# Performance work log

Measured on AMD Instinct MI355X. Metric: run time of the kernel, lower is better.

## Reference

```python
"""One inference step of a 1-layer hybrid streaming encoder (Griffin-style parallel branches).

Layer (per layer l < DEPTH):
  xn = RMSNorm(x)
  [x_rnn | x_pool | gate_logits] = xn @ w_in        (one combined input projection)
  branch A: causal depthwise conv (width 4) -> RG-LRU (block-diagonal gates, per-token scan)
  branch B: multi-scale causal trailing-mean pooling (windows 2,4,8,16 on 4 channel groups),
            minus the token, per-group linear map, per-channel scale
  merged = sigmoid(g_A) * (A @ w_br_lru) + sigmoid(g_B) * (B @ w_br_pool)
  x = x + merged @ w_out
  x = x + ConvFFN(RMSNorm(x))    (up-projection -> causal depthwise conv width 3 -> GeGLU -> down)
final RMSNorm.

Inputs:
  x_prompt (BATCH, SEQ, D_MODEL)           first SEQ frames of new streams (positions 0..SEQ-1)
  x_sample (DEC_BATCH, DEC_SEQ, D_MODEL)   next frames of running streams (positions PAST_LEN..)
  state_lru_h    (DEPTH, DEC_BATCH, D_RNN)                 RG-LRU hidden state
  state_lru_conv (DEPTH, DEC_BATCH, LRU_CONV-1, D_RNN)     last 3 RG-LRU conv input rows
  state_pool     (DEPTH, DEC_BATCH, POOL_HIST, D_POOL)     last 15 pooling input rows
  state_ffn_conv (DEPTH, DEC_BATCH, FFN_CONV-1, 2*D_FF)    last 2 up-projected FFN rows
  followed by the weights (leading DEPTH axis per layer, norm_final shared).
Output tuple:
  (y_prompt (BATCH, SEQ, D_MODEL), y_sample (DEC_BATCH, DEC_SEQ, D_MODEL),
   new_lru_h_prompt (DEPTH, BATCH, D_RNN), new_lru_conv_prompt (DEPTH, BATCH, 3, D_RNN),
   new_pool_prompt (DEPTH, BATCH, 15, D_POOL), new_ffn_conv_prompt (DEPTH, BATCH, 2, 2*D_FF),
   new_lru_h_sample (DEPTH, DEC_BATCH, D_RNN), new_lru_conv_sample (DEPTH, DEC_BATCH, 3, D_RNN),
   new_pool_sample (DEPTH, DEC_BATCH, 15, D_POOL), new_ffn_conv_sample (DEPTH, DEC_BATCH, 2, 2*D_FF))
"""
import jax, jax.numpy as jnp
from jax import lax

D_MODEL = 1024
BATCH = 8
SEQ = 4096
DEPTH = 1
DEC_BATCH = 16
DEC_SEQ = 16
PAST_LEN = 2048

D_RNN = D_MODEL
N_LRU_BLOCKS = 16
LRU_BLOCK = D_RNN // N_LRU_BLOCKS
LRU_CONV = 4
LRU_C = 8.0
D_POOL = D_MODEL
POOL_WINDOWS = (2, 4, 8, 16)
N_POOL_GROUPS = len(POOL_WINDOWS)
POOL_GROUP = D_POOL // N_POOL_GROUPS
POOL_HIST = max(POOL_WINDOWS) - 1
N_BRANCH = 2
D_IN = D_RNN + D_POOL + N_BRANCH * D_MODEL
D_FF = 3 * D_MODEL
FFN_CONV = 3
EPS = 1e-6


def rmsnorm(x, g):
    xf = x.astype(jnp.float32)
    y = xf * lax.rsqrt(jnp.mean(xf * xf, axis=-1, keepdims=True) + EPS)
    return (y * g.astype(jnp.float32)).astype(x.dtype)


def causal_dwconv(x, prev, w, b):
    width = w.shape[0]
    t_len = x.shape[1]
    buf = jnp.concatenate([prev.astype(x.dtype), x], axis=1)
    y = buf[:, 0:t_len] * w[0]
    for k in range(1, width):
        y = y + buf[:, k:k + t_len] * w[k]
    return y + b, buf[:, -(width - 1):]


def rg_lru(u, h0, w_a, b_a, w_x, b_x, lam):
    bsz, t_len, _ = u.shape
    ub = u.reshape(bsz, t_len, N_LRU_BLOCKS, LRU_BLOCK)
    r = jax.nn.sigmoid(jnp.einsum('btnc,ncd->btnd', ub, w_a).reshape(bsz, t_len, D_RNN) + b_a)
    i = jax.nn.sigmoid(jnp.einsum('btnc,ncd->btnd', ub, w_x).reshape(bsz, t_len, D_RNN) + b_x)
    log_a = (-LRU_C * r.astype(jnp.float32)) * jax.nn.softplus(-lam.astype(jnp.float32))
    a = jnp.exp(log_a)
    mult = jnp.sqrt(-jnp.expm1(2.0 * log_a))
    b = mult * (i * u).astype(jnp.float32)
    b = b.at[:, 0].add(a[:, 0] * h0.astype(jnp.float32))

    def combine(left, right):
        a1, b1 = left
        a2, b2 = right
        return a1 * a2, a2 * b1 + b2

    _, h = lax.associative_scan(combine, (a, b), axis=1)
    return h.astype(u.dtype), h[:, -1]


def multiscale_pool(p, prev, offset, w_pool, scale):
    bsz, t_len, _ = p.shape
    buf = jnp.concatenate([prev.astype(p.dtype), p], axis=1)
    buf_f = buf.astype(jnp.float32)
    cs = jnp.concatenate([jnp.zeros((bsz, 1, D_POOL), jnp.float32), jnp.cumsum(buf_f, axis=1)], axis=1)
    end = cs[:, POOL_HIST + 1:]
    pos = offset + jnp.arange(t_len)
    outs = []
    for g, w in enumerate(POOL_WINDOWS):
        sl = slice(g * POOL_GROUP, (g + 1) * POOL_GROUP)
        start = POOL_HIST + 1 - w
        s = end[..., sl] - cs[:, start:start + t_len, sl]
        cnt = jnp.minimum(pos + 1, w).astype(jnp.float32)[None, :, None]
        outs.append(s / cnt)
    pooled = (jnp.concatenate(outs, axis=-1) - p.astype(jnp.float32)).astype(p.dtype)
    pooled = pooled.reshape(bsz, t_len, N_POOL_GROUPS, POOL_GROUP)
    y = jnp.einsum('btgc,gcd->btgd', pooled, w_pool).reshape(bsz, t_len, D_POOL) * scale
    return y, buf[:, -POOL_HIST:]


def conv_ffn(xn, prev, w_up, w_conv, b_conv, w_down):
    h = xn @ w_up
    h, new_buf = causal_dwconv(h, prev, w_conv, b_conv)
    g, v = h[..., :D_FF], h[..., D_FF:]
    return (jax.nn.gelu(g) * v) @ w_down, new_buf


def trunk_layer(x, h0, lru_buf, pool_buf, ffn_buf, offset,
                norm_mix, w_in, conv_lru_w, conv_lru_b, w_ra, b_ra, w_ix, b_ix, lru_lambda,
                w_pool, pool_scale, w_br_lru, w_br_pool, w_out,
                norm_ffn, w_up, conv_ffn_w, conv_ffn_b, w_down):
    bsz, t_len, _ = x.shape
    xn = rmsnorm(x, norm_mix)
    z = xn @ w_in
    x_rnn = z[..., :D_RNN]
    x_pool = z[..., D_RNN:D_RNN + D_POOL]
    gate_logits = z[..., D_RNN + D_POOL:].reshape(bsz, t_len, N_BRANCH, D_MODEL)
    u, new_lru_buf = causal_dwconv(x_rnn, lru_buf, conv_lru_w, conv_lru_b)
    h, h_last = rg_lru(u, h0, w_ra, b_ra, w_ix, b_ix, lru_lambda)
    pp, new_pool_buf = multiscale_pool(x_pool, pool_buf, offset, w_pool, pool_scale)
    gates = jax.nn.sigmoid(gate_logits)
    merged = gates[:, :, 0] * (h @ w_br_lru) + gates[:, :, 1] * (pp @ w_br_pool)
    x = x + merged @ w_out
    f, new_ffn_buf = conv_ffn(rmsnorm(x, norm_ffn), ffn_buf, w_up, conv_ffn_w, conv_ffn_b, w_down)
    x = x + f
    return x, h_last, new_lru_buf, new_pool_buf, new_ffn_buf


def run_stack(x, st_h, st_lru, st_pool, st_ffn, offset, layer_w, norm_final):
    hs, lrus, pools, ffns = [], [], [], []
    for l in range(DEPTH):
        x, h_last, lb, pb, fb = trunk_layer(x, st_h[l], st_lru[l], st_pool[l], st_ffn[l], offset,
                                           *[w[l] for w in layer_w])
        hs.append(h_last)
        lrus.append(lb)
        pools.append(pb)
        ffns.append(fb)
    return (rmsnorm(x, norm_final), jnp.stack(hs), jnp.stack(lrus), jnp.stack(pools), jnp.stack(ffns))


def setup_inputs(seed: int = 0) -> dict:
    key = jax.random.key(seed)
    ks = jax.random.split(key, 32)

    def nrm(k, shape, scale):
        return jax.random.normal(k, shape, jnp.float32) * scale

    u_lam = jax.random.uniform(ks[12], (DEPTH, D_RNN), jnp.float32, 0.9, 0.999)
    return {
        'x_prompt': nrm(ks[0], (BATCH, SEQ, D_MODEL), 1.0),
        'x_sample': nrm(ks[1], (DEC_BATCH, DEC_SEQ, D_MODEL), 1.0),
        'state_lru_h': nrm(ks[2], (DEPTH, DEC_BATCH, D_RNN), 0.5),
        'state_lru_conv': nrm(ks[3], (DEPTH, DEC_BATCH, LRU_CONV - 1, D_RNN), 1.0),
        'state_pool': nrm(ks[4], (DEPTH, DEC_BATCH, POOL_HIST, D_POOL), 1.0),
        'state_ffn_conv': nrm(ks[5], (DEPTH, DEC_BATCH, FFN_CONV - 1, 2 * D_FF), 1.0),
        'norm_mix': 1.0 + nrm(ks[6], (DEPTH, D_MODEL), 0.02),
        'w_in': nrm(ks[7], (DEPTH, D_MODEL, D_IN), D_MODEL ** -0.5),
        'conv_lru_w': nrm(ks[8], (DEPTH, LRU_CONV, D_RNN), 0.5),
        'conv_lru_b': nrm(ks[9], (DEPTH, D_RNN), 0.02),
        'w_ra': nrm(ks[10], (DEPTH, N_LRU_BLOCKS, LRU_BLOCK, LRU_BLOCK), LRU_BLOCK ** -0.5),
        'b_ra': nrm(ks[11], (DEPTH, D_RNN), 0.02),
        'w_ix': nrm(ks[13], (DEPTH, N_LRU_BLOCKS, LRU_BLOCK, LRU_BLOCK), LRU_BLOCK ** -0.5),
        'b_ix': nrm(ks[14], (DEPTH, D_RNN), 0.02),
        'lru_lambda': jnp.log(u_lam) - jnp.log1p(-u_lam),
        'w_pool': nrm(ks[15], (DEPTH, N_POOL_GROUPS, POOL_GROUP, POOL_GROUP), POOL_GROUP ** -0.5),
        'pool_scale': 1.0 + nrm(ks[16], (DEPTH, D_POOL), 0.02),
        'w_br_lru': nrm(ks[17], (DEPTH, D_RNN, D_MODEL), D_RNN ** -0.5),
        'w_br_pool': nrm(ks[18], (DEPTH, D_POOL, D_MODEL), D_POOL ** -0.5),
        'w_out': nrm(ks[19], (DEPTH, D_MODEL, D_MODEL), D_MODEL ** -0.5),
        'norm_ffn': 1.0 + nrm(ks[20], (DEPTH, D_MODEL), 0.02),
        'w_up': nrm(ks[21], (DEPTH, D_MODEL, 2 * D_FF), D_MODEL ** -0.5),
        'conv_ffn_w': nrm(ks[22], (DEPTH, FFN_CONV, 2 * D_FF), 0.5),
        'conv_ffn_b': nrm(ks[23], (DEPTH, 2 * D_FF), 0.02),
        'w_down': nrm(ks[24], (DEPTH, D_FF, D_MODEL), D_FF ** -0.5),
        'norm_final': 1.0 + nrm(ks[25], (D_MODEL,), 0.02),
    }


def reference(x_prompt, x_sample, state_lru_h, state_lru_conv, state_pool, state_ffn_conv,
              norm_mix, w_in, conv_lru_w, conv_lru_b, w_ra, b_ra, w_ix, b_ix, lru_lambda,
              w_pool, pool_scale, w_br_lru, w_br_pool, w_out,
              norm_ffn, w_up, conv_ffn_w, conv_ffn_b, w_down, norm_final):
    layer_w = (norm_mix, w_in, conv_lru_w, conv_lru_b, w_ra, b_ra, w_ix, b_ix, lru_lambda,
               w_pool, pool_scale, w_br_lru, w_br_pool, w_out,
               norm_ffn, w_up, conv_ffn_w, conv_ffn_b, w_down)
    dt = x_prompt.dtype
    p_h0 = jnp.zeros((DEPTH, BATCH, D_RNN), jnp.float32)
    p_lru0 = jnp.zeros((DEPTH, BATCH, LRU_CONV - 1, D_RNN), dt)
    p_pool0 = jnp.zeros((DEPTH, BATCH, POOL_HIST, D_POOL), dt)
    p_ffn0 = jnp.zeros((DEPTH, BATCH, FFN_CONV - 1, 2 * D_FF), dt)
    y_prompt, p_h, p_lru, p_pool, p_ffn = run_stack(x_prompt, p_h0, p_lru0, p_pool0, p_ffn0, 0,
                                                    layer_w, norm_final)
    y_sample, s_h, s_lru, s_pool, s_ffn = run_stack(x_sample, state_lru_h, state_lru_conv, state_pool,
                                                    state_ffn_conv, PAST_LEN, layer_w, norm_final)
    return (y_prompt, y_sample, p_h, p_lru, p_pool, p_ffn, s_h, s_lru, s_pool, s_ffn)
```

## Files before the change

### kernel.hip

```cpp
#include <hip/hip_runtime.h>
#include <cstdio>
#include <cstdint>
#define MK_ONE_LAUNCH 1
namespace pg8 {
#define PG8_LAS __attribute__((address_space(3)))
typedef unsigned short bf16_t;
typedef short bf16x8 __attribute__((ext_vector_type(8)));
typedef float f32x4 __attribute__((ext_vector_type(4)));
typedef unsigned u32x4 __attribute__((ext_vector_type(4)));
typedef unsigned u32x2 __attribute__((ext_vector_type(2)));
constexpr int BM = 256, BK = 64, HALF = 128, HTB = HALF * BK * 2  , STAGE_BYTES = 8 * HTB, NXCD = 8, WGM = 8;

__host__ __device__ __forceinline__ int lds_byte(int r, int c) { const int st = (r >> 4) * 2 + (c >> 5), rr = r & 15, cc = c & 31, ob = rr * 64 + cc * 2; return st * 1024 + (ob ^ (((ob >> 9) & 1) << 5)); }
__host__ __device__ __forceinline__ void stage_rc(int b, int& R, int& C) { const int st = b / 1024, sb = b % 1024, swz = sb ^ (((sb >> 9) & 1) << 5); R = (st >> 1) * 16 + swz / 64; C = (st & 1) * 32 + (swz % 64) / 2; }
__host__ __device__ __forceinline__ int perm32(int rho) { const int n = rho >> 4, i = rho & 15; return 8 * (i >> 2) + 4 * n + (i & 3); }
__host__ __device__ __forceinline__ int amap_row(int R) { return 128 * (R >> 6) + 8 * (R & 15) + ((R >> 4) & 3); }

struct Unit { int pm, pn; };
struct Gemm { const bf16_t* A; const bf16_t* Bt; int K, lda, ldb; };

struct StaticOrder {
    int nM, nN, nwg, G, c;
    __host__ __device__ void init(int M, int N, int G_, int c_) { nM = M / BM; nN = N / BM; nwg = nM * nN; G = G_; c = c_; }
    __host__ __device__ bool next(int i, Unit& u) const {
// ... 56 lines not shown
    S.a_ready(cur);
    if constexpr (SP2) {
        PG8_STAGE(PG8_SB(0, 0), cB, voffB); PG8_STAGE(PG8_SB(0, 1), cB + hstepB, voffB); PG8_STAGE(PG8_SA(0, 0), cA, voffA); PG8_STAGE(PG8_SA(0, 1), cA + hstepA, voffA);
        if (wr == 1) PG8_BAR;
        PG8_WAIT_V(2); PG8_BAR;
        PG8_STAGE(PG8_SB(1, 0), cB + kstep, voffB); PG8_STAGE(PG8_SA(1, 0), cA + kstep, voffA); PG8_STAGE(PG8_SB(1, 1), cB + hstepB + kstep, voffB);
        PG8_WAIT_V(6); PG8_BAR;
    } else {
        PG8_STAGE(PG8_SB(0, 0), cB, voffB); PG8_STAGE(PG8_SA(0, 0), cA, voffA); PG8_STAGE(PG8_SB(0, 1), cB + hstepB, voffB); PG8_STAGE(PG8_SA(0, 1), cA + hstepA, voffA);
        if (wr == 1) PG8_BAR;
        PG8_WAIT_V(4); PG8_BAR;
        PG8_STAGE(PG8_SB(1, 0), cB + kstep, voffB); PG8_STAGE(PG8_SA(1, 0), cA + kstep, voffA); PG8_STAGE(PG8_SB(1, 1), cB + hstepB + kstep, voffB);
        PG8_WAIT_V(6); PG8_BAR;
    }
    for (;;) {
        const bool has_next = S.next(ui + 1, nxt);
        const char* nA = has_next ? (const char*)g.A + (size_t)nxt.pm * tstepA : cA; const char* nB = has_next ? (const char*)g.Bt + (size_t)nxt.pn * tstepB : cB;
        for (int t = 0; t < nt; t += 2) {
            const bool last = (t == nt - 2);
            const char* a1 = cA + (size_t)(t + 1) * kstep;
            const char* a2 = last ? nA : cA + (size_t)(t + 2) * kstep; const char* b2 = last ? nB : cB + (size_t)(t + 2) * kstep;
            const char* a3 = a2 + kstep; const char* b3 = b2 + kstep;
            if (last && has_next) S.a_ready(nxt);
            if constexpr (Epi::MID) { if (t == (nt >> 1)) E.template mid<2, 2>(acc, cur, 0, 0, wr, wc, fr, fq); }
            if constexpr (SP2) {
            PG8_LDB(B0, 0, 0); PG8_LDB(B1, 0, 1); PG8_SCHED; PG8_LDA(At, 0, 0); PG8_STAGE(PG8_SA(1, 1), a1 + hstepA, voffA);
            PG8_WAIT_V(8); PG8_WAIT_L(0); PG8_BAR; PG8_MMA(0, 0, At, B0); PG8_MMA(0, 1, At, B1); PG8_BAR; PG8_SCHED;
            PG8_LDA(At, 0, 1); PG8_STAGE(PG8_SB(0, 0), b2, voffB); PG8_STAGE(PG8_SB(0, 1), b2 + hstepB, voffB); PG8_STAGE(PG8_SA(0, 0), a2, voffA);
            PG8_WAIT_V(8); PG8_WAIT_L(0); PG8_BAR; PG8_MMA(1, 0, At, B0); PG8_MMA(1, 1, At, B1); PG8_BAR; PG8_SCHED;
            PG8_LDB(B0, 1, 0); PG8_LDB(B1, 1, 1); PG8_SCHED; PG8_LDA(At, 1, 0); PG8_STAGE(PG8_SA(0, 1), a2 + hstepA, voffA);
            PG8_WAIT_V(8); PG8_WAIT_L(0); PG8_BAR; PG8_MMA(0, 0, At, B0); PG8_MMA(0, 1, At, B1); PG8_BAR; PG8_SCHED;
            PG8_LDA(At, 1, 1); PG8_STAGE(PG8_SB(1, 0), b3, voffB); PG8_STAGE(PG8_SB(1, 1), b3 + hstepB, voffB); PG8_STAGE(PG8_SA(1, 0), a3, voffA);
            PG8_WAIT_V(8); PG8_WAIT_L(0); PG8_BAR; PG8_MMA(1, 0, At, B0); PG8_MMA(1, 1, At, B1); PG8_BAR; PG8_SCHED;
            } else {
            PG8_LDB(B0, 0, 0); PG8_SCHED; PG8_LDA(At, 0, 0); PG8_STAGE(PG8_SA(1, 1), a1 + hstepA, voffA);
            PG8_WAIT_L(8); PG8_BAR; PG8_WAIT_L(0); PG8_MMA(0, 0, At, B0); PG8_BAR; PG8_SCHED;
            PG8_LDB(B1, 0, 1); PG8_STAGE(PG8_SB(0, 0), b2, voffB);
            PG8_BAR; PG8_WAIT_L(0); PG8_MMA(0, 1, At, B1); PG8_BAR;
            PG8_LDA(At, 0, 1); PG8_STAGE(PG8_SA(0, 0), a2, voffA);
            PG8_BAR; PG8_WAIT_L(0); PG8_MMA(1, 0, At, B0); PG8_BAR; PG8_SCHED;
            PG8_STAGE(PG8_SB(0, 1), b2 + hstepB, voffB);
            PG8_WAIT_V(6); PG8_BAR; PG8_MMA(1, 1, At, B1); PG8_BAR;
            PG8_LDB(B0, 1, 0); PG8_SCHED; PG8_LDA(At, 1, 0); PG8_STAGE(PG8_SA(0, 1), a2 + hstepA, voffA);
            PG8_WAIT_L(8); PG8_BAR; PG8_WAIT_L(0); PG8_MMA(0, 0, At, B0); PG8_BAR; PG8_SCHED;
            PG8_LDB(B1, 1, 1); PG8_STAGE(PG8_SB(1, 0), b3, voffB);
            PG8_BAR; PG8_WAIT_L(0); PG8_MMA(0, 1, At, B1); PG8_BAR;
            PG8_LDA(At, 1, 1); PG8_STAGE(PG8_SA(1, 0), a3, voffA);
// ... 24 lines not shown
#undef PG8_STAGE
#undef PG8_LDA
#undef PG8_LDB
#undef PG8_MMA
#undef PG8_WAIT_V
#undef PG8_WAIT_L
#undef PG8_BAR
#undef PG8_SCHED
}

template <int NB, class Epi>
__device__ __forceinline__ void sub_gemm(PG8_LAS unsigned char* lds, const Gemm g, int pm, int pn, int ai0, int bj0, const Epi& E) {
    int tid_ = threadIdx.x; asm volatile("" : "+v"(tid_));
    const int tid = tid_, wid = __builtin_amdgcn_readfirstlane(tid >> 6), lane = tid & 63, wr = wid >> 2, wc = wid & 3, fr = lane & 15, fq = lane >> 4;
    const int nt = g.K / BK;
    unsigned voffA[2], voffB[2];
#pragma unroll
    for (int i = 0; i < 2; ++i) { int R, C; stage_rc(tid * 16 + i * 8192, R, C); const int Rb = Epi::PERM ? ((R & ~31) + perm32(R & 31)) : R;
        voffA[i] = (unsigned)(R * g.lda + C) * 2u; voffB[i] = (unsigned)(Rb * g.ldb + C) * 2u; }
    const size_t kstep = (size_t)(BK * 2), hstepB = (size_t)HALF * g.ldb * 2;
    const unsigned ldsw = (unsigned)wid * 1024u;
    const int aoff = lds_byte(wr * 64 + fr, fq * 8), boff = lds_byte(wc * 32 + fr, fq * 8);
    const char* cA = (const char*)g.A + ((size_t)pm * BM + (size_t)ai0 * HALF) * g.lda * 2; const char* cB = (const char*)g.Bt + ((size_t)pn * BM + (size_t)bj0 * HALF) * g.ldb * 2;
#define SG_BUF(b, j) ((b) * 3 * HTB + (j) * HTB)
#define SG_STAGE(bufoff, gbase, voff) do { _Pragma("unroll") for (int _i = 0; _i < 2; ++_i) \
        __builtin_amdgcn_global_load_lds((const unsigned*)((const char*)(gbase) + (voff)[_i]), (PG8_LAS unsigned*)(lds + (bufoff) + ldsw + _i * 8192), 16, 0, 0); } while (0)
    f32x4 acc[1][NB][4][2];
#pragma unroll
    for (int b = 0; b < NB; ++b)
#pragma unroll
        for (int m = 0; m < 4; ++m)
#pragma unroll
            for (int n = 0; n < 2; ++n) acc[0][b][m][n] = (f32x4){0.f, 0.f, 0.f, 0.f};
    SG_STAGE(SG_BUF(0, 0), cA, voffA);
#pragma unroll
    for (int j = 0; j < NB; ++j) SG_STAGE(SG_BUF(0, 1 + j), cB + j * hstepB, voffB);
#pragma unroll 1
    for (int t = 0; t < nt; ++t) {
        const int cur = t & 1;
        if constexpr (Epi::MID) { if (t == (nt >> 1)) E.template mid<1, NB>(acc, Unit{pm, pn}, ai0 * HALF, bj0 * HALF, wr, wc, fr, fq); }
        if (t + 1 < nt) {
            SG_STAGE(SG_BUF(cur ^ 1, 0), cA + (size_t)(t + 1) * kstep, voffA);
#pragma unroll
            for (int j = 0; j < NB; ++j) SG_STAGE(SG_BUF(cur ^ 1, 1 + j), cB + j * hstepB + (size_t)(t + 1) * kstep, voffB);
            if constexpr (NB == 1) asm volatile("s_waitcnt vmcnt(4)" ::: "memory"); else asm volatile("s_waitcnt vmcnt(6)" ::: "memory");
        } else asm volatile("s_waitcnt vmcnt(0)" ::: "memory");
        __builtin_amdgcn_s_barrier();
        bf16x8 At[4][2], Bf[NB][2][2];
#pragma unroll
        for (int m = 0; m < 4; ++m)
#pragma unroll
            for (int k = 0; k < 2; ++k) At[m][k] = *(const PG8_LAS bf16x8*)(lds + SG_BUF(cur, 0) + aoff + m * 2048 + k * 1024);
#pragma unroll
        for (int j = 0; j < NB; ++j)
#pragma unroll
            for (int n = 0; n < 2; ++n)
#pragma unroll
                for (int k = 0; k < 2; ++k) Bf[j][n][k] = *(const PG8_LAS bf16x8*)(lds + SG_BUF(cur, 1 + j) + boff + n * 2048 + k * 1024);
        asm volatile("s_waitcnt lgkmcnt(0)" ::: "memory"); __builtin_amdgcn_sched_barrier(0);
#pragma unroll
        for (int j = 0; j < NB; ++j)
#pragma unroll
            for (int m = 0; m < 4; ++m)
#pragma unroll
                for (int n = 0; n < 2; ++n)
#pragma unroll
                    for (int k = 0; k < 2; ++k) acc[0][j][m][n] = __builtin_amdgcn_mfma_f32_16x16x32_bf16(Bf[j][n][k], At[m][k], acc[0][j][m][n], 0, 0, 0);
        __builtin_amdgcn_s_barrier();
    }
    E.template run<1, NB>(acc, Unit{pm, pn}, ai0 * HALF, bj0 * HALF, wr, wc, fr, fq);
#undef SG_BUF
#undef SG_STAGE
}
}
constexpr int NWAVES = 8;
constexpr int DM = 1024, NBATCH = 8, SEQ = 4096, SBATCH = 16, SSEQ = 16, PAST = 2048;
constexpr int MP = NBATCH * SEQ, MS = SBATCH * SSEQ, M = MP + MS, NTILE = M / 256, STILE = MP / 256;
constexpr int DIN = 4096, DFF = 3072, DUP = 6144;
constexpr float EPS = 1e-6f;
constexpr size_t OFF_Y = 0, OFF_HP = (size_t)M * DM, OFF_LCP = OFF_HP + NBATCH * DM, OFF_PLP = OFF_LCP + NBATCH * 3 * DM, OFF_FCP = OFF_PLP + NBATCH * 15 * DM,
                 OFF_HS = OFF_FCP + NBATCH * 2 * DUP, OFF_LCS = OFF_HS + SBATCH * DM, OFF_PLS = OFF_LCS + SBATCH * 3 * DM, OFF_FCS = OFF_PLS + SBATCH * 15 * DM,
                 OUT_TOTAL = OFF_FCS + SBATCH * 2 * DUP;
constexpr size_t MiB = 1u << 20;
constexpr size_t WS_CTL = 0, CTL_ZERO_BYTES = 64 * 1024;
constexpr size_t WS_WIN = 1 * MiB, WS_WCAT = 9 * MiB, WS_WOUT = 13 * MiB, WS_WUP = 15 * MiB, WS_WDN = 27 * MiB, WS_WG = 33 * MiB;
constexpr size_t WS_SSQ = 33 * MiB + 512 * 1024, WS_SSQ2 = 37 * MiB + 768 * 1024, WS_SUMM = WS_SSQ;
static_assert(WS_SSQ + (size_t)M * 128 <= WS_SSQ2 && WS_SSQ2 + (size_t)M * 128 <= 42 * MiB, "ssq map");
constexpr size_t WS_R0 = 42 * MiB, WS_R1 = 107 * MiB, WS_R2 = 236 * MiB, WS_R3 = 365 * MiB, WS_WBP = 494 * MiB, WS_WPOOL = 496 * MiB, WS_HA = 497 * MiB, WS_HB = 499 * MiB, WS_END = 501 * MiB;
static_assert((size_t)M * DM * 2 <= WS_R1 - WS_R0 && (size_t)M * 2048 * 2 <= WS_R2 - WS_R1 && (size_t)M * 2048 * 2 <= WS_R3 - WS_R2 && (size_t)M * 2048 * 2 <= WS_END - WS_R3 && (size_t)M * DFF * 2 <= WS_END - WS_R2, "ws map");
constexpr int CW_BAR = 1024, CW_PANEL = 8192;
constexpr int RING_BYTES = 131072;
constexpr int MISC_OFF = RING_BYTES, RS_OFF = RING_BYTES + 512, EDGE_START_OFF = RS_OFF + 4096, EDGE_MID_OFF = EDGE_START_OFF + 2048, EDGE_PREV_OFF = EDGE_MID_OFF + 2048;
constexpr int CWL_OFF = EDGE_PREV_OFF + 4096;
constexpr int LDS_BYTES = 155648;
static_assert(CWL_OFF + 4096 <= LDS_BYTES, "LDS map");
// ... 541 lines not shown
#pragma unroll
    for (int nb = 0; nb < 4; ++nb) {
        const int ch = 16 * nb + i16, gch = n * 64 + ch;
        float c;
        if (!samp) {
            c = CIN[ch];
#pragma unroll
            for (int w = 0; w < 8; ++w) { const f32x2v s = SEG[w * 64 + ch]; if (w < wave) c = s.y + s.x * c; }
#pragma unroll
            for (int f = 0; f < 4; ++f) if (f < fq) c = Hf[nb][f] + Pf[nb][f] * c;
        } else {
            const int sq = 2 * wave + (fq >> 1);
            c = p.in[I_STH][(size_t)sq * DM + gch];
            if (fq & 1) { const float pp = (fq == 1) ? Pf[nb][0] : Pf[nb][2], hh = (fq == 1) ? Hf[nb][0] : Hf[nb][2]; c = hh + pp * c; }
        }
        bf16* hp = HP + (size_t)(pm * 256 + T0) * 2048 + gch; float hlast = 0.f;
#pragma unroll
        for (int q = 0; q < 8; ++q) { const float h = hloc[nb][q] + pc[nb][q] * c; hp[(size_t)q * 2048] = (bf16)f2bf(h); hlast = h; }
        if (!samp) { if ((pm & 15) == 15 && wave == 7 && fq == 3) p.out[OFF_HP + (size_t)(pm >> 4) * DM + gch] = hlast; }
        else if (fq & 1) p.out[OFF_HS + (size_t)(2 * wave + (fq >> 1)) * DM + gch] = hlast;
    }
}

constexpr int XL_BYTES = 33280, XL_SEG = 2 * XL_BYTES, XL_CW = XL_SEG + 4096;
__device__ __forceinline__ void lru_task(const KP& p, LAS unsigned char* lds, int s, int n, int hf, int tid, int lane, int wave) {
    const bf16* ZR = (const bf16*)(p.ws + WS_R1); const bf16* Wg_t = (const bf16*)(p.ws + WS_WG); bf16* HP = (bf16*)(p.ws + WS_R3);
    typedef float f32x2v __attribute__((ext_vector_type(2)));
    LAS f32x2v* SEG = (LAS f32x2v*)(lds + XL_SEG); LAS float* CW = (LAS float*)(lds + XL_CW);
    const int i16 = lane & 15, fq = lane >> 4;
    const float* cwl = p.in[I_CLW]; const float* cbl = p.in[I_CLB];
    const size_t rowbase = (size_t)s * SEQ;
    __syncthreads();
    if (tid < 320) { const int tp = tid >> 6, c = tid & 63; CW[tid] = tp < 4 ? cwl[tp * DM + n * 64 + c] : cbl[n * 64 + c]; }
    for (int idx = tid; idx < 259 * 8; idx += NWAVES * 64) { const int row = idx >> 3, ck = idx & 7; v4u v = {0u, 0u, 0u, 0u};
        if (row >= 3) v = *(const v4u*)(ZR + (rowbase + row - 3) * 2048 + n * 64 + ck * 8);
        *(LAS v4u*)(lds + row * 128 + ck * 16) = v; }
    bf16x8 bR[2][2], bI[2][2]; float c0[2], c1[2], c2[2], c3[2], cbv[2], bra[2], bix[2], c8[2], cin[2];
#pragma unroll
    for (int b2 = 0; b2 < 2; ++b2) { const int ch = 16 * (2 * hf + b2) + i16, gch = n * 64 + ch;
#pragma unroll
        for (int ks = 0; ks < 2; ++ks) { bR[b2][ks] = *(const bf16x8*)(Wg_t + (size_t)(n * 64 + ch) * 64 + 8 * fq + 32 * ks); bI[b2][ks] = *(const bf16x8*)(Wg_t + (size_t)((16 + n) * 64 + ch) * 64 + 8 * fq + 32 * ks); }
        c0[b2] = cwl[gch]; c1[b2] = cwl[DM + gch]; c2[b2] = cwl[2 * DM + gch]; c3[b2] = cwl[3 * DM + gch]; cbv[b2] = cbl[gch];
        bra[b2] = p.in[I_BRA][gch]; bix[b2] = p.in[I_BIX][gch];
        const float zz = -p.in[I_LAM][gch]; c8[b2] = -8.0f * (fmaxf(zz, 0.f) + log1pf(expf(-fabsf(zz)))) * 1.4426950408889634f;
        cin[b2] = 0.f; }
    __syncthreads();
    for (int tt = 0; tt < 16; ++tt) {
        LAS unsigned char* XR = lds + (tt & 1) * XL_BYTES; LAS unsigned char* XN_ = lds + ((tt + 1) & 1) * XL_BYTES;
        v4u pf[5];
        if (tt < 15) {
#pragma unroll
            for (int k = 0; k < 5; ++k) { const int idx = tid + k * (NWAVES * 64); if (idx < 259 * 8) pf[k] = *(const v4u*)(ZR + (rowbase + 256 * (tt + 1) - 3 + (idx >> 3)) * 2048 + n * 64 + (idx & 7) * 8); } }
        bf16x8 fa[2][2];
#pragma unroll
        for (int ks = 0; ks < 2; ++ks) { const int ch0 = 32 * ks + 8 * fq; f32x4 w[4][2], bb[2];
#pragma unroll
            for (int tp = 0; tp < 4; ++tp) { w[tp][0] = *(const LAS f32x4*)(CW + tp * 64 + ch0); w[tp][1] = *(const LAS f32x4*)(CW + tp * 64 + ch0 + 4); }
            bb[0] = *(const LAS f32x4*)(CW + 256 + ch0); bb[1] = *(const LAS f32x4*)(CW + 256 + ch0 + 4);
#pragma unroll
            for (int m = 0; m < 2; ++m) { const int rb = 32 * wave + 8 * (i16 >> 2) + 4 * m + (i16 & 3); f32x4 u0 = bb[0], u1 = bb[1];
#pragma unroll
                for (int tp = 0; tp < 4; ++tp) { const v4u x = *(const LAS v4u*)(XR + (rb + tp) * 128 + ch0 * 2);
                    u0 += w[tp][0] * (f32x4){bflo(x.x), bfhi(x.x), bflo(x.y), bfhi(x.y)}; u1 += w[tp][1] * (f32x4){bflo(x.z), bfhi(x.z), bflo(x.w), bfhi(x.w)}; }
                v4u f; f.x = pg8::cvt_pk_bf16(u0[0], u0[1]); f.y = pg8::cvt_pk_bf16(u0[2], u0[3]); f.z = pg8::cvt_pk_bf16(u1[0], u1[1]); f.w = pg8::cvt_pk_bf16(u1[2], u1[3]);
                fa[m][ks] = __builtin_bit_cast(bf16x8, f); } }
        float hloc[2][8], pc[2][8], P8[2], H8[2];
        const int rb0 = 32 * wave + 8 * fq;
#pragma unroll
        for (int b2 = 0; b2 < 2; ++b2) { const int ch = 16 * (2 * hf + b2) + i16;
            f32x4 aR[2] = {{0.f, 0.f, 0.f, 0.f}, {0.f, 0.f, 0.f, 0.f}}, aI[2] = {{0.f, 0.f, 0.f, 0.f}, {0.f, 0.f, 0.f, 0.f}};
#pragma unroll
            for (int ks = 0; ks < 2; ++ks)
#pragma unroll
                for (int m = 0; m < 2; ++m) { aR[m] = __builtin_amdgcn_mfma_f32_16x16x32_bf16(fa[m][ks], bR[b2][ks], aR[m], 0, 0, 0); aI[m] = __builtin_amdgcn_mfma_f32_16x16x32_bf16(fa[m][ks], bI[b2][ks], aI[m], 0, 0, 0); }
            float x[11];
#pragma unroll
            for (int r = 0; r < 11; ++r) x[r] = __builtin_bit_cast(float, (unsigned)(*(const LAS unsigned short*)(XR + (rb0 + r) * 128 + ch * 2)) << 16);
            float hl = 0.f, P = 1.f;
#pragma unroll
            for (int q = 0; q < 8; ++q) {
                const float u = cbv[b2] + c0[b2] * x[q] + c1[b2] * x[q + 1] + c2[b2] * x[q + 2] + c3[b2] * x[q + 3];
                const float r = sigmoidf_fast(aR[q >> 2][q & 3] + bra[b2]), ig = sigmoidf_fast(aI[q >> 2][q & 3] + bix[b2]);
                const float a = __builtin_amdgcn_exp2f(r * c8[b2]);
                const float b = __builtin_amdgcn_sqrtf(fmaxf(__builtin_fmaf(-a, a, 1.0f), 0.f)) * ig * u;
                hl = __builtin_fmaf(a, hl, b); P = P * a; hloc[b2][q] = hl; pc[b2][q] = P; }
            P8[b2] = P; H8[b2] = hl; }
        float Pf[2][4], Hf[2][4];
#pragma unroll
        for (int b2 = 0; b2 < 2; ++b2)
#pragma unroll
            for (int f = 0; f < 4; ++f) { Pf[b2][f] = __shfl(P8[b2], i16 + 16 * f); Hf[b2][f] = __shfl(H8[b2], i16 + 16 * f); }
        if (fq == 0) {
#pragma unroll
            for (int b2 = 0; b2 < 2; ++b2) { float hw = 0.f, pw = 1.f;
#pragma unroll
                for (int f = 0; f < 4; ++f) { hw = __builtin_fmaf(Pf[b2][f], hw, Hf[b2][f]); pw *= Pf[b2][f]; }
                SEG[(tt & 1) * 256 + wave * 32 + 16 * b2 + i16] = (f32x2v){pw, hw}; } }
        if (tt < 15) {
#pragma unroll
            for (int k = 0; k < 5; ++k) { const int idx = tid + k * (NWAVES * 64); if (idx < 259 * 8) *(LAS v4u*)(XN_ + (idx >> 3) * 128 + (idx & 7) * 16) = pf[k]; } }
        LDS_WAIT(); __syncthreads();
#pragma unroll
        for (int b2 = 0; b2 < 2; ++b2) { const int ch = 16 * (2 * hf + b2) + i16, gch = n * 64 + ch;
            float c = cin[b2], call = cin[b2];
#pragma unroll
            for (int w = 0; w < 8; ++w) { const f32x2v sg = SEG[(tt & 1) * 256 + w * 32 + 16 * b2 + i16]; call = __builtin_fmaf(sg.x, call, sg.y); if (w < wave) c = __builtin_fmaf(sg.x, c, sg.y); }
            cin[b2] = call;
#pragma unroll
            for (int f = 0; f < 4; ++f) if (f < fq) c = __builtin_fmaf(Pf[b2][f], c, Hf[b2][f]);
            bf16* hp = HP + (rowbase + 256 * tt + rb0) * 2048 + gch; float hlast = 0.f;
#pragma unroll
            for (int q = 0; q < 8; ++q) { const float h = __builtin_fmaf(pc[b2][q], c, hloc[b2][q]); hp[(size_t)q * 2048] = (bf16)f2bf(h); hlast = h; }
            if (tt == 15 && wave == 7 && fq == 3) p.out[OFF_HP + (size_t)s * DM + gch] = hlast; }
    }
}

__device__ __forceinline__ v4u pool_load8(const KP& p, const bf16* ZR, int pm, int tt, int run, int ch) {
    const bool samp = (pm == STILE); v4u w = {0u, 0u, 0u, 0u};
    if (!samp) { if (256 * (pm & 15) + tt >= 0) w = *(const v4u*)(ZR + (size_t)(pm * 256 + tt) * 2048 + 1024 + ch); }
    else { const int tl = tt - 16 * run;
        if (tl < 0) { const float* s = p.in[I_STPOOL] + (size_t)(run * 15 + 15 + tl) * DM + ch; const f32x4 a = *(const f32x4*)s, b = *(const f32x4*)(s + 4);
            w.x = pk2(a[0], a[1]); w.y = pk2(a[2], a[3]); w.z = pk2(b[0], b[1]); w.w = pk2(b[2], b[3]); }
        else w = *(const v4u*)(ZR + (size_t)(MP + tt) * 2048 + 1024 + ch); }
// ... 12 lines not shown
#pragma unroll
        for (int r = 0; r < W - 1 + 8; ++r) raw[r] = pool_load8(p, ZR, pm, tf - (W - 1) + r, run, ch);
        float s[8];
#pragma unroll
        for (int e = 0; e < 8; ++e) s[e] = 0.f;
#pragma unroll
        for (int r = 0; r < W - 1; ++r) { float v[8]; unpack8(raw[r], v);
#pragma unroll
            for (int e = 0; e < 8; ++e) s[e] += v[e]; }
#pragma unroll
        for (int i = 0; i < 8; ++i) {
            const int cnt = min(pos0 + i + 1, W); const float inv = 1.0f / (float)cnt; float o[8], v[8], vo[8]; unpack8(raw[W - 1 + i], v); unpack8(raw[i], vo);
#pragma unroll
            for (int e = 0; e < 8; ++e) { s[e] += v[e]; o[e] = s[e] * inv - v[e]; }
            v4u ow; ow.x = pk2(o[0], o[1]); ow.y = pk2(o[2], o[3]); ow.z = pk2(o[4], o[5]); ow.w = pk2(o[6], o[7]);
            *(v4u*)(HP + (size_t)(pm * 256 + tf + i) * 2048 + 1024 + ch) = ow;
#pragma unroll
            for (int e = 0; e < 8; ++e) s[e] -= vo[e];
        }
    }
}
__device__ __forceinline__ void pool_unit(const KP& p, int pm, int g, int tid) {
    if (g == 0) pool_unit_w<2>(p, pm, g, tid); else if (g == 1) pool_unit_w<4>(p, pm, g, tid); else if (g == 2) pool_unit_w<8>(p, pm, g, tid); else pool_unit_w<16>(p, pm, g, tid);
}
__device__ __forceinline__ void state_copy(const KP& p, int gtid, int gthreads) {
    const bf16* ZR = (const bf16*)(p.ws + WS_R1);
    constexpr int N1 = NBATCH * 3 * DM, N2 = NBATCH * 15 * DM, N3 = SBATCH * 3 * DM, N4 = SBATCH * 15 * DM;
    constexpr int NT = N1 + N2 + N3 + N4;
    for (int i0 = gtid; i0 < NT; i0 += 4 * gthreads) {
        unsigned short raw[4]; float* dsts[4];
#pragma unroll
        for (int k = 0; k < 4; ++k) { const int i = i0 + k * gthreads; raw[k] = 0; dsts[k] = nullptr;
            if (i < NT) { int r = i; size_t row, col; float* dst;
                if (r < N1) { const int b = r / (3 * DM), kk = (r / DM) % 3, c = r % DM; row = (size_t)b * SEQ + SEQ - 3 + kk; col = c; dst = p.out + OFF_LCP + r; }
                else if ((r -= N1) < N2) { const int b = r / (15 * DM), kk = (r / DM) % 15, c = r % DM; row = (size_t)b * SEQ + SEQ - 15 + kk; col = 1024 + c; dst = p.out + OFF_PLP + r; }
                else if ((r -= N2) < N3) { const int b = r / (3 * DM), kk = (r / DM) % 3, c = r % DM; row = (size_t)MP + b * SSEQ + SSEQ - 3 + kk; col = c; dst = p.out + OFF_LCS + r; }
                else { r -= N3; const int b = r / (15 * DM), kk = (r / DM) % 15, c = r % DM; row = (size_t)MP + b * SSEQ + SSEQ - 15 + kk; col = 1024 + c; dst = p.out + OFF_PLS + r; }
                raw[k] = ZR[row * 2048 + col]; dsts[k] = dst; } }
#pragma unroll
        for (int k = 0; k < 4; ++k) if (dsts[k]) *dsts[k] = __builtin_bit_cast(float, (unsigned)raw[k] << 16);
    }
}

template <int MODE = 0> __device__ __forceinline__ void strip_pre(const KP& p, LAS unsigned char* lds, int pm0, int pn, int cnt, int tid, int lane, int wave) {
    const float* SSQ = (const float*)(p.ws + WS_SSQ); const bf16* XG2 = (const bf16*)(p.ws + WS_R1); const bf16* Wup_t = (const bf16*)(p.ws + WS_WUP);
    LAS float* RS = (LAS float*)(lds + RS_OFF); LAS float* ES = (LAS float*)(lds + EDGE_START_OFF); LAS float* CWL = (LAS float*)(lds + CWL_OFF);
// ... 76 lines not shown
    bf16* XN = (bf16*)(ws + WS_R0); bf16* MG = (bf16*)(ws + WS_R0); bf16* ZR = (bf16*)(ws + WS_R1); bf16* XG2 = (bf16*)(ws + WS_R1);
    bf16* GT = (bf16*)(ws + WS_R2); bf16* HP = (bf16*)(ws + WS_R3); bf16* ACT = (bf16*)(ws + WS_R2);
    bf16* Win_t = (bf16*)(ws + WS_WIN); bf16* Wcat_t = (bf16*)(ws + WS_WCAT); bf16* Wout_t = (bf16*)(ws + WS_WOUT); bf16* Wup_t = (bf16*)(ws + WS_WUP); bf16* Wdn_t = (bf16*)(ws + WS_WDN);
    float* SSQ = (float*)(ws + WS_SSQ); float* SSQ2 = (float*)(ws + WS_SSQ2);
    float* Y = p.out + OFF_Y;

    PH(0) { REPBAR(); p0_prologue(p, lds, vcu, G, wave, lane); }
    SEAM(0);
    PH(1) { REPBAR();
        pg8::Gemm g{XN, Win_t, DM, DM, DM}; pg8::StaticOrder S; S.init(MP, DIN, G, bx);
        EpiZ E{ZR, GT};
        const bool wfirst = (G > 64) && bx >= 64 && (bx & 1);
        for (int su = bx; su < 64; su += G) pg8::sub_gemm<1>(lds, g, STILE, su >> 2, (su >> 1) & 1, su & 1, E);
        if (wfirst) { p1_weights(p, lds, (bx - 64) * NWAVES + wave, (G - 64) * NWAVES, wave, lane); __syncthreads(); }
        pg8::gemm_phase<EpiZ, pg8::StaticOrder, PG8_ALIGN, PG8_SP2>(lds, g, S, E);
        if (G > 64) { if (bx >= 64 && !wfirst) p1_weights(p, lds, (bx - 64) * NWAVES + wave, (G - 64) * NWAVES, wave, lane); } else p1_weights(p, lds, bx * NWAVES + wave, G * NWAVES, wave, lane);
    }
    SEAM(1);
    PH(2) { REPBAR();
        state_copy(p, bx * NWAVES * 64 + tid, G * NWAVES * 64);
        for (int su = bx; su < 64; su += G) {
            const int g_ = su >> 4, q = su & 15; pg8::Gemm gw_{(const bf16*)(ws + WS_WBP) + 256 * g_, (const bf16*)(ws + WS_WPOOL) + (size_t)g_ * 65536, 256, DM, 256};
            EpiW EW{Wcat_t + 1024 + 256 * g_}; pg8::sub_gemm<1>(lds, gw_, q >> 2, 0, (q >> 1) & 1, q & 1, EW); }
        for (int t = bx; t < NBATCH * 32; t += G) lru_task(p, lds, t >> 5, (t >> 1) & 15, t & 1, tid, lane, wave);
        for (int L = bx; L < 16 + NTILE * 4; L += G) {
            if (L < 16) lru_unit<true>(p, lds, STILE, L, tid, lane, wave);
            else { const int r = L - 16; pool_unit(p, r >> 2, r & 3, tid); }
        }
    }
    if (IN(2) && IN(4)) xcd_barrier(bar);
    PH(4) { REPBAR();
        pg8::Gemm g{HP, Wcat_t, 2048, 2048, 2048}; pg8::StaticOrder S; S.init(MP, DM, G, bx);
        EpiBr E{GT, MG};
        pg8::gemm_phase<EpiBr, pg8::StaticOrder, PG8_ALIGN, PG8_SP2>(lds, g, S, E);
        for (int su = bx; su < 16; su += G) pg8::sub_gemm<1>(lds, g, STILE, su >> 2, (su >> 1) & 1, su & 1, E);
    }
    if (IN(4) && IN(6)) xcd_barrier(bar);
    PH(6) { REPBAR();
        pg8::Gemm g{MG, Wout_t, DM, DM, DM}; pg8::StaticOrder S; S.init(MP, DM, G, bx);
        EpiRes<false> E{p.in[I_XP], p.in[I_XS], Y, XG2, SSQ};
        pg8::gemm_phase<EpiRes<false>, pg8::StaticOrder, PG8_ALIGN, PG8_SP2>(lds, g, S, E);
        for (int su = bx; su < 16; su += G) pg8::sub_gemm<1>(lds, g, STILE, su >> 2, (su >> 1) & 1, su & 1, E);
    }
    SEAM(6);
    PH(7) { REPBAR();
        pg8::Gemm g{XG2, Wup_t, DM, DM, DM};
        { EpiUpS ES{ACT, p.in[I_CFW], p.in[I_CFB], p.in[I_STFFN], p.out + OFF_FCS, SSQ};
          for (int su = bx; su < 48; su += G) pg8::sub_gemm<2>(lds, g, STILE, su >> 1, su & 1, 0, ES); }
        for (int sidx = vcu; sidx < 768; sidx += G) {
            const int rg = sidx >> 8, v = sidx & 255, x = v >> 5, w = v & 31, pm0 = 4 * (4 * x + (w >> 3)), pn = 8 * rg + (w & 7);
            strip_pre(p, lds, pm0, pn, 4, tid, lane, wave);
// ... 44 lines not shown
        for (int sidx = vcu; sidx < 768; sidx += G) {
            const int rg = sidx >> 8, v = sidx & 255, x = v >> 5, w = v & 31, pm0 = 4 * (4 * x + (w >> 3)), pn = 8 * rg + (w & 7);
            strip_pre(p, lds, pm0, pn, 4, tid, lane, wave);
            pg8::StripOrder S{pm0, pn, 4};
            EpiUp E{ACT, p.in[I_CFW], p.in[I_CFB], p.in[I_STFFN], p.out + OFF_FCP, p.out + OFF_FCS, lds, pm0, HP + (size_t)bx * 256 * 128, nullptr, nullptr};
            pg8::gemm_phase<EpiUp, pg8::StripOrder, true, PG8_SP2>(lds, g, S, E);
        }
#elif EXP == 7
        pg8::Gemm g{XG2, Wup_t, DM, DM, DM};
        for (int sidx = vcu; sidx < 768; sidx += G) {
            const int rg = sidx >> 8, v = sidx & 255, x = v >> 5, w = v & 31, pm0 = 4 * (4 * x + (w >> 3)), pn = 8 * rg + (w & 7);
            strip_pre(p, lds, pm0, pn, 4, tid, lane, wave);
            pg8::StripOrder S{pm0, pn, 4}; EpiNull<true> E;
            pg8::gemm_phase<EpiNull<true>, pg8::StripOrder, true, PG8_SP2>(lds, g, S, E);
        }
#elif EXP == 8 || EXP == 9
        pg8::Gemm g{XG2, Wup_t, DM, DM, DM};
        for (int sidx = vcu; sidx < 768; sidx += G) {
            const int rg = sidx >> 8, v = sidx & 255, x = v >> 5, w = v & 31, pm0 = 4 * (4 * x + (w >> 3)), pn = 8 * rg + (w & 7);
            strip_pre<EXP - 7>(p, lds, pm0, pn, 4, tid, lane, wave);
            pg8::StripOrder S{pm0, pn, 4}; EpiNull<true> E;
            pg8::gemm_phase<EpiNull<true>, pg8::StripOrder, true, PG8_SP2>(lds, g, S, E);
        }
#elif EXP == 4
        pg8::Gemm g{ACT, Wdn_t, DFF, DFF, DFF}; pg8::StaticOrder S; S.init(MP, DM, G, bx); EpiNull<false> E;
        pg8::gemm_phase<EpiNull<false>, pg8::StaticOrder, true, PG8_SP2>(lds, g, S, E);
#endif
    }
#endif
    if (!fuse_final) { SEAM(9);
        PH(10) { REPBAR(); final_norm(p, vcu * NWAVES + wave, G * NWAVES, lane); } }
#undef IN
#undef SEAM
}

extern "C" void kernel_launch(void* const* d_in, const int* in_sizes, int n_in, void* d_out, int out_size, void* d_ws, size_t ws_size, hipStream_t stream) {
    static int grid = 0;
    if (grid == 0) {
        if (n_in != 26 || in_sizes[0] != MP * DM || (size_t)out_size != OUT_TOTAL || ws_size < WS_END) {
            fprintf(stderr, "kernel_launch: unexpected shapes: n_in %d in0 %d out %d ws %zu (need %zu)\n", n_in, n_in > 0 ? in_sizes[0] : -1, out_size, ws_size, (size_t)WS_END); grid = -1; return; }
        int dev = 0, cus = 0, per_cu = 0;
        if (hipGetDevice(&dev) != hipSuccess || hipDeviceGetAttribute(&cus, hipDeviceAttributeMultiprocessorCount, dev) != hipSuccess) { fprintf(stderr, "kernel_launch: device query failed\n"); grid = -1; return; }
        if (hipFuncSetAttribute((const void*)mk_fwd, hipFuncAttributeMaxDynamicSharedMemorySize, LDS_BYTES) != hipSuccess) { fprintf(stderr, "kernel_launch: hipFuncSetAttribute failed\n"); grid = -1; return; }
        if (hipOccupancyMaxActiveBlocksPerMultiprocessor(&per_cu, (const void*)mk_fwd, NWAVES * 64, LDS_BYTES) != hipSuccess || per_cu < 1) {
            fprintf(stderr, "kernel_launch: occupancy query reports %d blocks per CU\n", per_cu); (void)hipGetLastError(); per_cu = 1; }
        grid = cus;
// ... 22 lines not shown
```

Baseline: 1.347 ms.

## Deepen sub-GEMM pipeline, pad LRU LDS rows, split pooling into LDS halves

Several changes land together. The single-B sub_gemm now keeps up to four buffers in flight instead of two, and the GEMM's mid-epilogue gains staggered barriers. The LRU task's LDS row stride is padded from 128 to 144 bytes to cut bank conflicts. Prompt pooling is replaced by an LDS-staged half-group kernel that computes the running sums in registers, and half the CUs run it before the LRU scan instead of after. Experiment-only EXP branches are also added. These trade more LDS use and extra barriers for better load overlap and balance.

```diff
diff --git a/kernel.hip b/kernel.hip
--- a/kernel.hip
+++ b/kernel.hip
@@ -102,7 +102,8 @@
             const char* a2 = last ? nA : cA + (size_t)(t + 2) * kstep; const char* b2 = last ? nB : cB + (size_t)(t + 2) * kstep;
             const char* a3 = a2 + kstep; const char* b3 = b2 + kstep;
             if (last && has_next) S.a_ready(nxt);
-            if constexpr (Epi::MID) { if (t == (nt >> 1)) E.template mid<2, 2>(acc, cur, 0, 0, wr, wc, fr, fq); }
+            if constexpr (Epi::MID) { if (t == (nt >> 1)) {
+                if (wr == 0) PG8_BAR; E.template mid<2, 2>(acc, cur, 0, 0, wr, wc, fr, fq); if (wr == 1) PG8_BAR; } }
             if constexpr (SP2) {
             PG8_LDB(B0, 0, 0); PG8_LDB(B1, 0, 1); PG8_SCHED; PG8_LDA(At, 0, 0); PG8_STAGE(PG8_SA(1, 1), a1 + hstepA, voffA);
             PG8_WAIT_V(8); PG8_WAIT_L(0); PG8_BAR; PG8_MMA(0, 0, At, B0); PG8_MMA(0, 1, At, B1); PG8_BAR; PG8_SCHED;
@@ -173,9 +174,12 @@
     const unsigned ldsw = (unsigned)wid * 1024u;
     const int aoff = lds_byte(wr * 64 + fr, fq * 8), boff = lds_byte(wc * 32 + fr, fq * 8);
     const char* cA = (const char*)g.A + ((size_t)pm * BM + (size_t)ai0 * HALF) * g.lda * 2; const char* cB = (const char*)g.Bt + ((size_t)pn * BM + (size_t)bj0 * HALF) * g.ldb * 2;
-#define SG_BUF(b, j) ((b) * 3 * HTB + (j) * HTB)
+    constexpr int NBUF = (NB == 1) ? 4 : 2, LPT = 2 * (1 + NB);
+#define SG_BUF(b, j) ((b) * (1 + NB) * HTB + (j) * HTB)
 #define SG_STAGE(bufoff, gbase, voff) do { _Pragma("unroll") for (int _i = 0; _i < 2; ++_i) \
         __builtin_amdgcn_global_load_lds((const unsigned*)((const char*)(gbase) + (voff)[_i]), (PG8_LAS unsigned*)(lds + (bufoff) + ldsw + _i * 8192), 16, 0, 0); } while (0)
+#define SG_STAGE_TILE(t_) do { const int b_ = (t_) % NBUF; SG_STAGE(SG_BUF(b_, 0), cA + (size_t)(t_) * kstep, voffA); \
+        _Pragma("unroll") for (int j = 0; j < NB; ++j) SG_STAGE(SG_BUF(b_, 1 + j), cB + j * hstepB + (size_t)(t_) * kstep, voffB); } while (0)
     f32x4 acc[1][NB][4][2];
 #pragma unroll
     for (int b = 0; b < NB; ++b)
@@ -183,19 +187,16 @@
         for (int m = 0; m < 4; ++m)
 #pragma unroll
             for (int n = 0; n < 2; ++n) acc[0][b][m][n] = (f32x4){0.f, 0.f, 0.f, 0.f};
-    SG_STAGE(SG_BUF(0, 0), cA, voffA);
-#pragma unroll
-    for (int j = 0; j < NB; ++j) SG_STAGE(SG_BUF(0, 1 + j), cB + j * hstepB, voffB);
+#pragma unroll
+    for (int t = 0; t < NBUF - 1; ++t) SG_STAGE_TILE(t);
 #pragma unroll 1
     for (int t = 0; t < nt; ++t) {
-        const int cur = t & 1;
+        const int cur = t % NBUF;
         if constexpr (Epi::MID) { if (t == (nt >> 1)) E.template mid<1, NB>(acc, Unit{pm, pn}, ai0 * HALF, bj0 * HALF, wr, wc, fr, fq); }
-        if (t + 1 < nt) {
-            SG_STAGE(SG_BUF(cur ^ 1, 0), cA + (size_t)(t + 1) * kstep, voffA);
-#pragma unroll
-            for (int j = 0; j < NB; ++j) SG_STAGE(SG_BUF(cur ^ 1, 1 + j), cB + j * hstepB + (size_t)(t + 1) * kstep, voffB);
-            if constexpr (NB == 1) asm volatile("s_waitcnt vmcnt(4)" ::: "memory"); else asm volatile("s_waitcnt vmcnt(6)" ::: "memory");
-        } else asm volatile("s_waitcnt vmcnt(0)" ::: "memory");
+        if (t + NBUF - 1 < nt) { SG_STAGE_TILE(t + NBUF - 1); asm volatile("s_waitcnt vmcnt(%0)" :: "n"((NBUF - 1) * LPT) : "memory"); }
+        else if (NBUF >= 3 && t + 2 < nt) asm volatile("s_waitcnt vmcnt(%0)" :: "n"(NBUF >= 3 ? 2 * LPT : 0) : "memory");
+        else if (NBUF >= 2 && t + 1 < nt) asm volatile("s_waitcnt vmcnt(%0)" :: "n"(LPT) : "memory");
+        else asm volatile("s_waitcnt vmcnt(0)" ::: "memory");
         __builtin_amdgcn_s_barrier();
         bf16x8 At[4][2], Bf[NB][2][2];
 #pragma unroll
@@ -222,6 +223,7 @@
     E.template run<1, NB>(acc, Unit{pm, pn}, ai0 * HALF, bj0 * HALF, wr, wc, fr, fq);
 #undef SG_BUF
 #undef SG_STAGE
+#undef SG_STAGE_TILE
 }
 }
 constexpr int NWAVES = 8;
@@ -809,7 +811,7 @@
     }
 }
 
-constexpr int XL_BYTES = 33280, XL_SEG = 2 * XL_BYTES, XL_CW = XL_SEG + 4096;
+constexpr int XL_RS = 144  , XL_BYTES = 259 * XL_RS + 16, XL_SEG = 2 * XL_BYTES, XL_CW = XL_SEG + 4096;
 __device__ __forceinline__ void lru_task(const KP& p, LAS unsigned char* lds, int s, int n, int hf, int tid, int lane, int wave) {
     const bf16* ZR = (const bf16*)(p.ws + WS_R1); const bf16* Wg_t = (const bf16*)(p.ws + WS_WG); bf16* HP = (bf16*)(p.ws + WS_R3);
     typedef float f32x2v __attribute__((ext_vector_type(2)));
@@ -821,7 +823,7 @@
     if (tid < 320) { const int tp = tid >> 6, c = tid & 63; CW[tid] = tp < 4 ? cwl[tp * DM + n * 64 + c] : cbl[n * 64 + c]; }
     for (int idx = tid; idx < 259 * 8; idx += NWAVES * 64) { const int row = idx >> 3, ck = idx & 7; v4u v = {0u, 0u, 0u, 0u};
         if (row >= 3) v = *(const v4u*)(ZR + (rowbase + row - 3) * 2048 + n * 64 + ck * 8);
-        *(LAS v4u*)(lds + row * 128 + ck * 16) = v; }
+        *(LAS v4u*)(lds + row * XL_RS + ck * 16) = v; }
     bf16x8 bR[2][2], bI[2][2]; float c0[2], c1[2], c2[2], c3[2], cbv[2], bra[2], bix[2], c8[2], cin[2];
 #pragma unroll
     for (int b2 = 0; b2 < 2; ++b2) { const int ch = 16 * (2 * hf + b2) + i16, gch = n * 64 + ch;
@@ -847,7 +849,7 @@
 #pragma unroll
             for (int m = 0; m < 2; ++m) { const int rb = 32 * wave + 8 * (i16 >> 2) + 4 * m + (i16 & 3); f32x4 u0 = bb[0], u1 = bb[1];
 #pragma unroll
-                for (int tp = 0; tp < 4; ++tp) { const v4u x = *(const LAS v4u*)(XR + (rb + tp) * 128 + ch0 * 2);
+                for (int tp = 0; tp < 4; ++tp) { const v4u x = *(const LAS v4u*)(XR + (rb + tp) * XL_RS + ch0 * 2);
                     u0 += w[tp][0] * (f32x4){bflo(x.x), bfhi(x.x), bflo(x.y), bfhi(x.y)}; u1 += w[tp][1] * (f32x4){bflo(x.z), bfhi(x.z), bflo(x.w), bfhi(x.w)}; }
                 v4u f; f.x = pg8::cvt_pk_bf16(u0[0], u0[1]); f.y = pg8::cvt_pk_bf16(u0[2], u0[3]); f.z = pg8::cvt_pk_bf16(u1[0], u1[1]); f.w = pg8::cvt_pk_bf16(u1[2], u1[3]);
                 fa[m][ks] = __builtin_bit_cast(bf16x8, f); } }
@@ -862,7 +864,7 @@
                 for (int m = 0; m < 2; ++m) { aR[m] = __builtin_amdgcn_mfma_f32_16x16x32_bf16(fa[m][ks], bR[b2][ks], aR[m], 0, 0, 0); aI[m] = __builtin_amdgcn_mfma_f32_16x16x32_bf16(fa[m][ks], bI[b2][ks], aI[m], 0, 0, 0); }
             float x[11];
 #pragma unroll
-            for (int r = 0; r < 11; ++r) x[r] = __builtin_bit_cast(float, (unsigned)(*(const LAS unsigned short*)(XR + (rb0 + r) * 128 + ch * 2)) << 16);
+            for (int r = 0; r < 11; ++r) x[r] = __builtin_bit_cast(float, (unsigned)(*(const LAS unsigned short*)(XR + (rb0 + r) * XL_RS + ch * 2)) << 16);
             float hl = 0.f, P = 1.f;
 #pragma unroll
             for (int q = 0; q < 8; ++q) {
@@ -885,7 +887,7 @@
                 SEG[(tt & 1) * 256 + wave * 32 + 16 * b2 + i16] = (f32x2v){pw, hw}; } }
         if (tt < 15) {
 #pragma unroll
-            for (int k = 0; k < 5; ++k) { const int idx = tid + k * (NWAVES * 64); if (idx < 259 * 8) *(LAS v4u*)(XN_ + (idx >> 3) * 128 + (idx & 7) * 16) = pf[k]; } }
+            for (int k = 0; k < 5; ++k) { const int idx = tid + k * (NWAVES * 64); if (idx < 259 * 8) *(LAS v4u*)(XN_ + (idx >> 3) * XL_RS + (idx & 7) * 16) = pf[k]; } }
         LDS_WAIT(); __syncthreads();
 #pragma unroll
         for (int b2 = 0; b2 < 2; ++b2) { const int ch = 16 * (2 * hf + b2) + i16, gch = n * 64 + ch;
@@ -944,6 +946,43 @@
 }
 __device__ __forceinline__ void pool_unit(const KP& p, int pm, int g, int tid) {
     if (g == 0) pool_unit_w<2>(p, pm, g, tid); else if (g == 1) pool_unit_w<4>(p, pm, g, tid); else if (g == 2) pool_unit_w<8>(p, pm, g, tid); else pool_unit_w<16>(p, pm, g, tid);
+}
+constexpr int PL_RS = 272;
+template <int W> __device__ __forceinline__ void pool_half_w(const KP& p, LAS unsigned char* lds, int pm, int g, int half, int tid) {
+    const bf16* ZR = (const bf16*)(p.ws + WS_R1); bf16* HP = (bf16*)(p.ws + WS_R3);
+    const int ch0 = 256 * g + 128 * half, t0seq = 256 * (pm & 15);
+    __syncthreads();
+    v4u st[9];
+#pragma unroll
+    for (int k = 0; k < 9; ++k) { const int idx = tid + k * (NWAVES * 64), row = idx >> 4, ck = idx & 15; st[k] = (v4u){0u, 0u, 0u, 0u};
+        if (idx < 271 * 16 && t0seq + row - 15 >= 0) st[k] = *(const v4u*)(ZR + (size_t)(pm * 256 + row - 15) * 2048 + 1024 + ch0 + ck * 8); }
+#pragma unroll
+    for (int k = 0; k < 9; ++k) { const int idx = tid + k * (NWAVES * 64); if (idx < 271 * 16) *(LAS v4u*)(lds + (idx >> 4) * PL_RS + (idx & 15) * 16) = st[k]; }
+    __syncthreads();
+    const int oct = tid & 15, tf = 8 * (tid >> 4), pos0 = t0seq + tf;
+    v4u raw[W - 1 + 8];
+#pragma unroll
+    for (int r = 0; r < W - 1 + 8; ++r) raw[r] = *(const LAS v4u*)(lds + (tf - (W - 1) + r + 15) * PL_RS + oct * 16);
+    float s[8];
+#pragma unroll
+    for (int e = 0; e < 8; ++e) s[e] = 0.f;
+#pragma unroll
+    for (int r = 0; r < W - 1; ++r) { float v[8]; unpack8(raw[r], v);
+#pragma unroll
+        for (int e = 0; e < 8; ++e) s[e] += v[e]; }
+#pragma unroll
+    for (int i = 0; i < 8; ++i) {
+        const int cnt = min(pos0 + i + 1, W); const float inv = __builtin_amdgcn_rcpf((float)cnt); float o[8], v[8], vo[8]; unpack8(raw[W - 1 + i], v); unpack8(raw[i], vo);
+#pragma unroll
+        for (int e = 0; e < 8; ++e) { s[e] += v[e]; o[e] = s[e] * inv - v[e]; }
+        v4u ow; ow.x = pg8::cvt_pk_bf16(o[0], o[1]); ow.y = pg8::cvt_pk_bf16(o[2], o[3]); ow.z = pg8::cvt_pk_bf16(o[4], o[5]); ow.w = pg8::cvt_pk_bf16(o[6], o[7]);
+        *(v4u*)(HP + (size_t)(pm * 256 + tf + i) * 2048 + 1024 + ch0 + oct * 8) = ow;
+#pragma unroll
+        for (int e = 0; e < 8; ++e) s[e] -= vo[e];
+    }
+}
+__device__ __forceinline__ void pool_half(const KP& p, LAS unsigned char* lds, int pm, int g, int half, int tid) {
+    if (g == 0) pool_half_w<2>(p, lds, pm, g, half, tid); else if (g == 1) pool_half_w<4>(p, lds, pm, g, half, tid); else if (g == 2) pool_half_w<8>(p, lds, pm, g, half, tid); else pool_half_w<16>(p, lds, pm, g, half, tid);
 }
 __device__ __forceinline__ void state_copy(const KP& p, int gtid, int gthreads) {
     const bf16* ZR = (const bf16*)(p.ws + WS_R1);
@@ -1066,11 +1105,14 @@
         for (int su = bx; su < 64; su += G) {
             const int g_ = su >> 4, q = su & 15; pg8::Gemm gw_{(const bf16*)(ws + WS_WBP) + 256 * g_, (const bf16*)(ws + WS_WPOOL) + (size_t)g_ * 65536, 256, DM, 256};
             EpiW EW{Wcat_t + 1024 + 256 * g_}; pg8::sub_gemm<1>(lds, gw_, q >> 2, 0, (q >> 1) & 1, q & 1, EW); }
+        const bool pool_first = ((bx >> 3) & 1) != 0;
+        if (pool_first) { for (int L = bx; L < 4 * 2 * STILE; L += G) { const int g_ = L / (2 * STILE), r = L % (2 * STILE); pool_half(p, lds, r >> 1, g_, r & 1, tid); } }
         for (int t = bx; t < NBATCH * 32; t += G) lru_task(p, lds, t >> 5, (t >> 1) & 15, t & 1, tid, lane, wave);
-        for (int L = bx; L < 16 + NTILE * 4; L += G) {
+        for (int L = bx; L < 16 + 4; L += G) {
             if (L < 16) lru_unit<true>(p, lds, STILE, L, tid, lane, wave);
-            else { const int r = L - 16; pool_unit(p, r >> 2, r & 3, tid); }
-        }
+            else pool_unit(p, STILE, L - 16, tid);
+        }
+        if (!pool_first) { for (int L = bx; L < 4 * 2 * STILE; L += G) { const int g_ = L / (2 * STILE), r = L % (2 * STILE); pool_half(p, lds, r >> 1, g_, r & 1, tid); } }
     }
     if (IN(2) && IN(4)) xcd_barrier(bar);
     PH(4) { REPBAR();
@@ -1161,6 +1203,16 @@
             pg8::StripOrder S{pm0, pn, 4}; EpiNull<true> E;
             pg8::gemm_phase<EpiNull<true>, pg8::StripOrder, true, PG8_SP2>(lds, g, S, E);
         }
+#elif EXP == 10
+        pg8::Gemm g{ACT, Wdn_t, DFF, DFF, DFF}; EpiNull<false> E;
+        for (int su = bx; su < 16; su += G) pg8::sub_gemm<1>(lds, g, STILE, su >> 2, (su >> 1) & 1, su & 1, E);
+#elif EXP == 11
+        pg8::Gemm g{XN, Win_t, DM, DM, DM}; EpiNull<false> E;
+        for (int su = bx; su < 64; su += G) pg8::sub_gemm<1>(lds, g, STILE, su >> 2, (su >> 1) & 1, su & 1, E);
+#elif EXP == 12
+        for (int t = bx; t < NBATCH * 32; t += G) lru_task(p, lds, t >> 5, (t >> 1) & 15, t & 1, tid, lane, wave);
+#elif EXP == 13
+        for (int L = bx + 16; L < 16 + NTILE * 4; L += G) { const int r = L - 16; pool_unit(p, r >> 2, r & 3, tid); }
 #elif EXP == 4
         pg8::Gemm g{ACT, Wdn_t, DFF, DFF, DFF}; pg8::StaticOrder S; S.init(MP, DM, G, bx); EpiNull<false> E;
         pg8::gemm_phase<EpiNull<false>, pg8::StaticOrder, true, PG8_SP2>(lds, g, S, E);
```

Result: no change. 1.332 ms (-1.1%).
